# Kernel optimization log

Hardware: AMD Instinct MI355X
Metric: run time of the kernel (lower is better)

Reference implementation:

```python
"""Two layers of a chunk-causal hybrid encoder trunk with parallel gated token mixers.

Inputs:  x (BATCH, SEQ, D_MODEL) float32 residual stream; c (BATCH, D_MODEL) float32 per-sequence
         conditioning vector; per-layer parameters stacked along a leading DEPTH axis.
Output:  (BATCH, SEQ, D_MODEL) float32.

Each layer: adaLN-modulated RMSNorm -> ONE combined input projection whose columns are split among
(A) sliding-window GQA with ALiBi and per-head sinks, (B) S5 complex-diagonal MIMO state-space scan + GLU,
(C) multi-scale trailing-mean pooling mixer, their SiLU gate paths and the per-branch merge gates;
each branch is gated by its SiLU path, projected to D_MODEL, merged by per-channel sigmoid gates,
passed through one output projection and added to the residual with an adaLN gate.
"""
import math
import jax, jax.numpy as jnp
from jax import lax
import numpy as np

D_MODEL = 1024
BATCH = 8
SEQ = 4096
DEPTH = 2

CHUNK = 64
N_HEADS = 8
N_KV_HEADS = 2
HEAD_DIM = 64
Q_PER_KV = N_HEADS // N_KV_HEADS
WINDOW = 128
WIN_CHUNKS = WINDOW // CHUNK
ATT_W = N_HEADS * HEAD_DIM
KV_W = N_KV_HEADS * HEAD_DIM
SSM_W = 512
SSM_GROUP = 16
SSM_GROUPS = SSM_W // SSM_GROUP
SSM_STATE = 64
POOL_W = 512
POOL_WINDOWS = (2, 4, 8, 16)
POOL_GROUPS = len(POOL_WINDOWS)
POOL_GW = POOL_W // POOL_GROUPS
N_BRANCH = 3
SPLIT_SIZES = (ATT_W, KV_W, KV_W, SSM_W, POOL_W, ATT_W, SSM_W, POOL_W, N_BRANCH * D_MODEL)
IN_W = sum(SPLIT_SIZES)
EPS = 1e-6
NEG_INF = -1e30


def rmsnorm(x, g):
    xf = x.astype(jnp.float32)
    y = xf * lax.rsqrt(jnp.mean(xf * xf, axis=-1, keepdims=True) + EPS)
    return (y * g.astype(jnp.float32)).astype(x.dtype)


def alibi_slopes(n):
    return jnp.asarray([2.0 ** (-8.0 * (h + 1) / n) for h in range(n)], dtype=jnp.float32)


def window_attention(q, k, v, sinks):
    """Chunk-causal banded GQA: each query chunk reads its own chunk and WIN_CHUNKS earlier chunks.
    q (B,L,H,hd), k/v (B,L,Hkv,hd), sinks (H,) -> (B,L,H*hd)."""
    b, l = q.shape[:2]
    nc = l // CHUNK
    pad = WIN_CHUNKS * CHUNK
    nk = (WIN_CHUNKS + 1) * CHUNK
    kp = jnp.pad(k, ((0, 0), (pad, 0), (0, 0), (0, 0))).reshape(b, nc + WIN_CHUNKS, CHUNK, N_KV_HEADS, HEAD_DIM)
    vp = jnp.pad(v, ((0, 0), (pad, 0), (0, 0), (0, 0))).reshape(b, nc + WIN_CHUNKS, CHUNK, N_KV_HEADS, HEAD_DIM)
    kb = jnp.concatenate([kp[:, j:j + nc] for j in range(WIN_CHUNKS + 1)], axis=2)
    vb = jnp.concatenate([vp[:, j:j + nc] for j in range(WIN_CHUNKS + 1)], axis=2)
    qb = q.reshape(b, nc, CHUNK, N_KV_HEADS, Q_PER_KV, HEAD_DIM)
    s = jnp.einsum('bcqkgd,bcskd->bckgqs', qb, kb).astype(jnp.float32) * (1.0 / math.sqrt(HEAD_DIM))
    qi = jnp.arange(CHUNK)[:, None]
    kj = jnp.arange(nk)[None, :]
    dist = jnp.abs(qi + pad - kj).astype(jnp.float32)
    slopes = alibi_slopes(N_HEADS).reshape(N_KV_HEADS, Q_PER_KV)
    s = s - slopes[:, :, None, None] * dist[None, None]
    valid = (jnp.arange(nc)[:, None] * CHUNK + jnp.arange(nk)[None, :]) >= pad
    s = jnp.where(valid[None, :, None, None, None, :], s, NEG_INF)
    sink = jnp.broadcast_to(sinks.astype(jnp.float32).reshape(N_KV_HEADS, Q_PER_KV)[None, None, :, :, None, None],
                            s.shape[:-1] + (1,))
    p = jax.nn.softmax(jnp.concatenate([s, sink], axis=-1), axis=-1)[..., :-1]
    o = jnp.einsum('bckgqs,bcskd->bcqkgd', p.astype(v.dtype), vb)
    return o.reshape(b, l, ATT_W)


def s5_layer(u, a_re, a_im, log_dt, b_re, b_im, c_re, c_im, d_skip, w_glu, b_glu):
    """S5: per group of 16 channels one 64-dim complex diagonal state (MIMO), ZOH discretised,
    associative scan over positions, y = Re(C state) + D u, then GELU and GLU. u (B,L,SSM_W)."""
    b, l = u.shape[:2]
    uf = u.astype(jnp.float32)
    lam = lax.complex(a_re.astype(jnp.float32), a_im.astype(jnp.float32))
    dt = jnp.exp(log_dt.astype(jnp.float32))[:, None]
    lam_bar = jnp.exp(lam * dt)
    bmat = lax.complex(b_re.astype(jnp.float32), b_im.astype(jnp.float32))
    b_bar = ((lam_bar - 1.0) / lam)[..., None] * bmat
    ug = uf.reshape(b, l, SSM_GROUPS, SSM_GROUP).astype(jnp.complex64)
    bu = jnp.einsum('gpc,blgc->blgp', b_bar, ug)
    a = jnp.broadcast_to(lam_bar, bu.shape)

    def combine(e1, e2):
        a1, x1 = e1
        a2, x2 = e2
        return a1 * a2, a2 * x1 + x2

    _, states = lax.associative_scan(combine, (a, bu), axis=1)
    cmat = lax.complex(c_re.astype(jnp.float32), c_im.astype(jnp.float32))
    y = jnp.real(jnp.einsum('gcp,blgp->blgc', cmat, states)).reshape(b, l, SSM_W)
    y = y + d_skip.astype(jnp.float32) * uf
    y = jax.nn.gelu(y)
    y = y * jax.nn.sigmoid(y @ w_glu.astype(jnp.float32) + b_glu.astype(jnp.float32))
    return y.astype(u.dtype)


def multiscale_pool(u, w_pool, pool_scale):
    """Four channel groups: trailing mean over 2/4/8/16 positions (cumulative-sum form) minus the
    token, per-group linear map, per-channel scale. u (B,L,POOL_W)."""
    b, l = u.shape[:2]
    uf = u.astype(jnp.float32).reshape(b, l, POOL_GROUPS, POOL_GW)
    cs = jnp.concatenate([jnp.zeros((b, 1, POOL_GROUPS, POOL_GW), jnp.float32), jnp.cumsum(uf, axis=1)], axis=1)
    t = jnp.arange(l)
    pooled = []
    for gi, w in enumerate(POOL_WINDOWS):
        csp = jnp.pad(cs[:, :, gi], ((0, 0), (w - 1, 0), (0, 0)))
        ssum = csp[:, w:w + l] - csp[:, :l]
        cnt = jnp.minimum(t + 1, w).astype(jnp.float32)[None, :, None]
        pooled.append(ssum / cnt - uf[:, :, gi])
    pooled = jnp.stack(pooled, axis=2)
    y = jnp.einsum('blgi,gio->blgo', pooled, w_pool.astype(jnp.float32)).reshape(b, l, POOL_W)
    return (y * pool_scale.astype(jnp.float32)).astype(u.dtype)


def setup_inputs(seed: int = 0) -> dict:
    key = jax.random.key(seed)
    ks = jax.random.split(key, 32)
    f32 = jnp.float32
    nrm = lambda k, shape, s: jax.random.normal(k, shape, f32) * s
    D = D_MODEL
    n_idx = jnp.arange(SSM_STATE, dtype=f32)
    a_re = -0.5 * (1.0 + 0.02 * jax.random.normal(ks[6], (DEPTH, SSM_GROUPS, SSM_STATE), f32))
    a_im = math.pi * n_idx[None, None, :] + 0.02 * jax.random.normal(ks[7], (DEPTH, SSM_GROUPS, SSM_STATE), f32)
    log_dt = jax.random.uniform(ks[8], (DEPTH, SSM_GROUPS), f32, math.log(1e-3), math.log(1e-1))
    return {
        "x": nrm(ks[0], (BATCH, SEQ, D), 1.0),
        "c": nrm(ks[1], (BATCH, D), 1.0),
        "norm_g": 1.0 + nrm(ks[2], (DEPTH, D), 0.02),
        "w_ada": nrm(ks[3], (DEPTH, D, 3 * D), 0.5 * D ** -0.5),
        "b_ada": nrm(ks[4], (DEPTH, 3 * D), 0.02),
        "w_in": nrm(ks[5], (DEPTH, D, IN_W), D ** -0.5),
        "attn_sinks": nrm(ks[9], (DEPTH, N_HEADS), 0.5),
        "ssm_a_re": a_re,
        "ssm_a_im": a_im,
        "ssm_log_dt": log_dt,
        "ssm_b_re": nrm(ks[10], (DEPTH, SSM_GROUPS, SSM_STATE, SSM_GROUP), (2 * SSM_GROUP) ** -0.5),
        "ssm_b_im": nrm(ks[11], (DEPTH, SSM_GROUPS, SSM_STATE, SSM_GROUP), (2 * SSM_GROUP) ** -0.5),
        "ssm_c_re": nrm(ks[12], (DEPTH, SSM_GROUPS, SSM_GROUP, SSM_STATE), (2 * SSM_STATE) ** -0.5),
        "ssm_c_im": nrm(ks[13], (DEPTH, SSM_GROUPS, SSM_GROUP, SSM_STATE), (2 * SSM_STATE) ** -0.5),
        "ssm_d": nrm(ks[14], (DEPTH, SSM_W), 1.0),
        "w_glu": nrm(ks[15], (DEPTH, SSM_W, SSM_W), SSM_W ** -0.5),
        "b_glu": nrm(ks[16], (DEPTH, SSM_W), 0.02),
        "w_pool": nrm(ks[17], (DEPTH, POOL_GROUPS, POOL_GW, POOL_GW), POOL_GW ** -0.5),
        "pool_scale": 1.0 + nrm(ks[18], (DEPTH, POOL_W), 0.1),
        "w_br_att": nrm(ks[19], (DEPTH, ATT_W, D), ATT_W ** -0.5),
        "w_br_ssm": nrm(ks[20], (DEPTH, SSM_W, D), SSM_W ** -0.5),
        "w_br_pool": nrm(ks[21], (DEPTH, POOL_W, D), POOL_W ** -0.5),
        "w_out": nrm(ks[22], (DEPTH, D, D), D ** -0.5),
        "final_g": 1.0 + nrm(ks[23], (D,), 0.02),
    }


def reference(x, c, norm_g, w_ada, b_ada, w_in, attn_sinks, ssm_a_re, ssm_a_im, ssm_log_dt,
              ssm_b_re, ssm_b_im, ssm_c_re, ssm_c_im, ssm_d, w_glu, b_glu, w_pool, pool_scale,
              w_br_att, w_br_ssm, w_br_pool, w_out, final_g):
    b, l, _ = x.shape
    split_idx = [int(v) for v in np.cumsum(SPLIT_SIZES)[:-1]]
    c_act = jax.nn.silu(c)
    for li in range(DEPTH):
        mod = c_act @ w_ada[li] + b_ada[li]
        shift, scale, gate = jnp.split(mod, 3, axis=-1)
        h = rmsnorm(x, norm_g[li]) * (1.0 + scale[:, None, :]) + shift[:, None, :]
        proj = h @ w_in[li]
        q, k, v, u_ssm, u_pool, z_att, z_ssm, z_pool, g_logits = jnp.split(proj, split_idx, axis=-1)
        y_att = window_attention(q.reshape(b, l, N_HEADS, HEAD_DIM),
                                 k.reshape(b, l, N_KV_HEADS, HEAD_DIM),
                                 v.reshape(b, l, N_KV_HEADS, HEAD_DIM), attn_sinks[li]) * jax.nn.silu(z_att)
        y_ssm = s5_layer(u_ssm, ssm_a_re[li], ssm_a_im[li], ssm_log_dt[li], ssm_b_re[li], ssm_b_im[li],
                         ssm_c_re[li], ssm_c_im[li], ssm_d[li], w_glu[li], b_glu[li]) * jax.nn.silu(z_ssm)
        y_pool = multiscale_pool(u_pool, w_pool[li], pool_scale[li]) * jax.nn.silu(z_pool)
        gates = jax.nn.sigmoid(g_logits).reshape(b, l, N_BRANCH, D_MODEL)
        merged = (gates[:, :, 0] * (y_att @ w_br_att[li])
                  + gates[:, :, 1] * (y_ssm @ w_br_ssm[li])
                  + gates[:, :, 2] * (y_pool @ w_br_pool[li]))
        x = x + gate[:, None, :] * (merged @ w_out[li])
    return rmsnorm(x, final_g)
```

## Files before the change

kernel.hip:

```cpp
#include <hip/hip_runtime.h>
#include <cstdio>
#include <cstdint>

#define LAS __attribute__((address_space(3)))
typedef unsigned short bf16_t;
typedef _Float16 bf16x8 __attribute__((ext_vector_type(8)));
typedef float f32x4 __attribute__((ext_vector_type(4)));
typedef float f32x2 __attribute__((ext_vector_type(2)));
typedef unsigned u32x4 __attribute__((ext_vector_type(4)));
typedef unsigned u32x2 __attribute__((ext_vector_type(2)));
typedef _Float16 h16x2_t __attribute__((ext_vector_type(2)));

constexpr int NB = 8, SEQ = 4096, DM = 1024, MT = NB * SEQ, DEPTH = 2, INW = 6400;
constexpr float EPS = 1e-6f;
constexpr int NWAVES = 8, NTHR = 512;

constexpr size_t MiB = 1u << 20;
constexpr size_t WS_MODP = 1 * MiB;
constexpr size_t WS_SSMLP = 4 * MiB;
constexpr size_t WS_SSMT = 5 * MiB;
constexpr size_t WS_SSMTW = 7 * MiB;
constexpr size_t WS_WIN = 13 * MiB;
constexpr size_t WS_WGLU = WS_WIN + (size_t)INW * DM * 2;
constexpr size_t WS_WPOOL = WS_WGLU + 512 * 512 * 2;
// ... 328 lines not shown
                    acc[ai][1][m][1][j] = g1 * acc[ai][0][m][1][j] + (first ? 0.f : acc[ai][1][m][1][j]); }
                if (last) { float v[8];
#pragma unroll
                    for (int j = 0; j < 4; ++j) { v[j] = acc[ai][1][m][0][j]; v[4 + j] = acc[ai][1][m][1][j]; }
                    *(u32x4*)(MG + (size_t)(row0 + ai * 128 + m * 16) * 1024 + col0) = pack8(v); } }
    }
};
__device__ __forceinline__ f32x4 mod4(const float* modp, const float* b_ada, int li, int b, int j) {
    f32x4 s = *(const f32x4*)(b_ada + li * 3072 + j);
#pragma unroll
    for (int sl = 0; sl < 8; ++sl) s += *(const f32x4*)(modp + ((size_t)((sl * 2 + li) * 8 + b)) * 3072 + j);
    return s;
}
template <bool IN16> struct EpiOut {
    static constexpr bool PERM = true;
    const void* xin; bf16_t* xout; const float* modp; const float* b_ada; int li;
    __device__ __forceinline__ void operator()(const pg8::Acc& acc, const pg8::Unit& u, int wr, int wc, int fr, int fq) const {
        const int row0 = u.pm * 256 + wr * 64 + fr, col0 = u.pn * 256 + wc * 32 + 8 * fq; const int b = u.pm >> 4;
        f32x4 gt[2][2];
#pragma unroll
        for (int bj = 0; bj < 2; ++bj)
#pragma unroll
            for (int n = 0; n < 2; ++n) gt[bj][n] = mod4(modp, b_ada, li, b, 2048 + col0 + bj * 128 + n * 4);
#pragma unroll
        for (int ai = 0; ai < 2; ++ai) {
            f32x4 xv[4][2][2]; u32x4 xh[4][2];
#pragma unroll
            for (int m = 0; m < 4; ++m)
#pragma unroll
                for (int bj = 0; bj < 2; ++bj) { const size_t off = (size_t)(row0 + ai * 128 + m * 16) * 1024 + col0 + bj * 128;
                    if (IN16) xh[m][bj] = *(const u32x4*)((const bf16_t*)xin + off);
                    else { xv[m][bj][0] = *(const f32x4*)((const float*)xin + off); xv[m][bj][1] = *(const f32x4*)((const float*)xin + off + 4); } }
            EPI_FENCE();
#pragma unroll
            for (int m = 0; m < 4; ++m)
#pragma unroll
                for (int bj = 0; bj < 2; ++bj) { const size_t off = (size_t)(row0 + ai * 128 + m * 16) * 1024 + col0 + bj * 128; float x[8], v[8];
                    if (IN16) unpack8(xh[m][bj], x);
                    else {
#pragma unroll
                        for (int j = 0; j < 4; ++j) { x[j] = xv[m][bj][0][j]; x[4 + j] = xv[m][bj][1][j]; } }
#pragma unroll
                    for (int j = 0; j < 4; ++j) { v[j] = x[j] + gt[bj][0][j] * acc[ai][bj][m][0][j]; v[4 + j] = x[4 + j] + gt[bj][1][j] * acc[ai][bj][m][1][j]; }
                    *(u32x4*)(xout + off) = pack8(v); }
            EPI_FENCE();
        }
    }
};

__device__ __forceinline__ void transpose_item(const float* W, int ldw, bf16_t* WT, int ldt, int row_off, int koff, LAS float* scr, int kb, int nb, int lane, const float scl = 1.0f) {
    const int k0 = 64 * kb, n0 = 32 * nb;
#pragma unroll 8
    for (int i = 0; i < 32; ++i) { const int kk = 2 * i + (lane >> 5); scr[kk * 33 + (lane & 31)] = W[(size_t)(k0 + kk) * ldw + n0 + (lane & 31)] * scl; }
    LDS_WAIT();
    const int c = lane & 7;
#pragma unroll
    for (int j = 0; j < 4; ++j) { const int n = (lane >> 3) + 8 * j; const LAS float* s = scr + (8 * c) * 33 + n;
        u32x4 o; o.x = pk2(s[0 * 33], s[1 * 33]); o.y = pk2(s[2 * 33], s[3 * 33]); o.z = pk2(s[4 * 33], s[5 * 33]); o.w = pk2(s[6 * 33], s[7 * 33]);
        *(u32x4*)(WT + (size_t)(row_off + n0 + n) * ldt + koff + k0 + 8 * c) = o; }
    LDS_WAIT();
}
constexpr float GATE_PRESCALE = -1.4426950408889634f;
__device__ __forceinline__ void convert_item(const Ctx& cx, int li, int r, LAS float* scr, int lane) {
    unsigned char* ws = cx.ws + (size_t)li * WS_L1OFF;
    constexpr int I_IN = 16 * 200, I_GLU = 8 * 16, I_POOL = 32, I_BR = 8 * 32;
    if (r < I_IN) { const int nb = r % 200; if (nb < 40 || nb >= 56) transpose_item(cx.in(5) + (size_t)li * DM * INW, INW, (bf16_t*)(ws + WS_WIN), 1024, 0, 0, scr, r / 200, nb, lane, (nb >= 104) ? GATE_PRESCALE : 1.0f); return; } r -= I_IN;
    if (r < I_GLU) { transpose_item(cx.in(15) + (size_t)li * 512 * 512, 512, (bf16_t*)(ws + WS_WGLU), 512, 0, 0, scr, r / 16, r % 16, lane); return; } r -= I_GLU;
    if (r < I_POOL) return; r -= I_POOL;
    if (r < I_BR) { transpose_item(cx.in(19) + (size_t)li * 512 * 1024, 1024, (bf16_t*)(ws + WS_WBA), 512, 0, 0, scr, r / 32, r % 32, lane); return; } r -= I_BR;
    if (r < I_BR) { transpose_item(cx.in(20) + (size_t)li * 512 * 1024, 1024, (bf16_t*)(ws + WS_WBS), 512, 0, 0, scr, r / 32, r % 32, lane); return; } r -= I_BR;
    if (r < I_BR) { transpose_item(cx.in(21) + (size_t)li * 512 * 1024, 1024, (bf16_t*)(ws + WS_WBP), 512, 0, 0, scr, r / 32, r % 32, lane); return; } r -= I_BR;
    transpose_item(cx.in(22) + (size_t)li * 1024 * 1024, 1024, (bf16_t*)(ws + WS_WOUT), 1024, 0, 0, scr, r / 32, r % 32, lane);
}
constexpr int CONV_ITEMS = 16 * 200 + 8 * 16 + 32 + 3 * 8 * 32 + 16 * 32;

__device__ __forceinline__ void build_ssm_tables(const Params& p, const Ctx& cx, LAS unsigned char* lds) {
    LAS float* pw = (LAS float*)lds;
    LAS float* bbd = pw + 64 * 17 * 2;
    LAS float* ccd = bbd + 64 * 16 * 2;
    LAS double* cof = (LAS double*)(ccd + 16 * 64 * 2);
    LAS float* Kj = (LAS float*)(cof + 128);
    const int tid = cx.tid;
    for (int item = cx.bid; item < DEPTH * 256; item += cx.G) {
        const int li = item >> 8, g = (item >> 3) & 31, part = item & 7, lg = li * 32 + g;
        unsigned char* wl = cx.ws + (size_t)li * WS_L1OFF;
        const double dt = exp((double)cx.in(9)[lg]);
        __syncthreads();
        if (tid < 64) {
            const double are = (double)cx.in(7)[lg * 64 + tid], aim = (double)cx.in(8)[lg * 64 + tid];
            const double zr = are * dt, zi = aim * dt, er = exp(zr), cs = cos(zi), sn = sin(zi), sh = sin(0.5 * zi);
            const double nr = expm1(zr) * cs - 2.0 * sh * sh, ni = er * sn, den = are * are + aim * aim;
            cof[tid * 2] = (nr * are + ni * aim) / den; cof[tid * 2 + 1] = (ni * are - nr * aim) / den;
            const double lr = er * cs, lim = er * sn; double pr = 1.0, pi = 0.0;
            for (int j = 0; j <= 16; ++j) { pw[(tid * 17 + j) * 2] = (float)pr; pw[(tid * 17 + j) * 2 + 1] = (float)pi; if (j < 16) { const double t_ = pr * lr - pi * lim; pi = pr * lim + pi * lr; pr = t_; } }
            if ((tid >> 3) == part) {
                const double Lr = pr, Li = pi; double qr = Lr, qi = Li;
                for (int j = 1; j <= 16; ++j) { ((f32x2*)(wl + WS_SSMLP))[(size_t)(g * 64 + tid) * 16 + j - 1] = (f32x2){(float)qr, (float)qi}; const double t_ = qr * Lr - qi * Li; qi = qr * Li + qi * Lr; qr = t_; } } }
        for (int t = tid; t < 1024; t += NTHR) { const int c = t >> 6, pp = t & 63; ccd[t * 2] = cx.in(12)[(size_t)(lg * 16 + c) * 64 + pp]; ccd[t * 2 + 1] = cx.in(13)[(size_t)(lg * 16 + c) * 64 + pp]; }
        __syncthreads();
        const double sc = exp2(rint(-log2(dt)));
        if (tid == 0 && part == 0) ((float*)(wl + WS_SSMLP + 256 * 1024))[g] = (float)(1.0 / sc);
        for (int t = tid; t < 1024; t += NTHR) { const int pp = t >> 4; const double cr = cof[pp * 2] * sc, ci = cof[pp * 2 + 1] * sc;
            const double xr = (double)cx.in(10)[(size_t)(lg * 64) * 16 + t], xi = (double)cx.in(11)[(size_t)(lg * 64) * 16 + t];
            bbd[t * 2] = (float)(cr * xr - ci * xi); bbd[t * 2 + 1] = (float)(cr * xi + ci * xr); }
        __syncthreads();
        for (int t = tid; t < 4096; t += NTHR) { const int j = t >> 8, co = (t >> 4) & 15, ci = t & 15;
            float a = 0.f;
            if (j <= 2 * part + 1) {
#pragma unroll 4
                for (int pp = 0; pp < 64; ++pp) { const float cr = ccd[(co * 64 + pp) * 2], cim = ccd[(co * 64 + pp) * 2 + 1], pr = pw[(pp * 17 + j) * 2], pi = pw[(pp * 17 + j) * 2 + 1];
                    const float gr = cr * pr - cim * pi, gi = cr * pi + cim * pr; a += gr * bbd[(pp * 16 + ci) * 2] - gi * bbd[(pp * 16 + ci) * 2 + 1]; } }
            Kj[t] = a; }
        __syncthreads();
        bf16_t* TW = (bf16_t*)(wl + WS_SSMTW) + (size_t)(g * 256 + part * 32) * 384;
        for (int t = tid; t < 32 * 48; t += NTHR) { const int rr = t / 48, ch = t % 48; const int s = 2 * part + (rr >> 4), co = rr & 15; float v[8];
            if (ch < 32) { const int sp = ch >> 1, ci0 = (ch & 1) * 8;
#pragma unroll
                for (int jj = 0; jj < 8; ++jj) v[jj] = (sp <= s) ? Kj[((s - sp) * 16 + co) * 16 + ci0 + jj] : 0.f; }
            else { const int k0 = (ch - 32) * 8;
#pragma unroll
                for (int jj = 0; jj < 8; ++jj) { const int kp = k0 + jj, pp = 8 * (kp >> 4) + 2 * ((kp >> 2) & 3) + ((kp & 3) >> 1);
                    const float cr = ccd[(co * 64 + pp) * 2], cim = ccd[(co * 64 + pp) * 2 + 1], pr = pw[(pp * 17 + s + 1) * 2], pi = pw[(pp * 17 + s + 1) * 2 + 1];
                    v[jj] = (kp & 1) ? -(cr * pi + cim * pr) : (cr * pr - cim * pi); } }
            *(u32x4*)(TW + (size_t)rr * 384 + ch * 8) = pack8(v); }
        bf16_t* WSM = (bf16_t*)(wl + WS_SSMT) + (size_t)(g * 128 + part * 16) * 256;
        for (int t = tid; t < 16 * 32; t += NTHR) { const int rr = t >> 5, ch = t & 31; const int pp = 8 * part + 2 * (rr >> 2) + ((rr & 3) >> 1), sp = ch >> 1, c0 = (ch & 1) * 8;
            const float pr = pw[(pp * 17 + 15 - sp) * 2], pi = pw[(pp * 17 + 15 - sp) * 2 + 1]; float v[8];
#pragma unroll
            for (int jj = 0; jj < 8; ++jj) { const float br = bbd[(pp * 16 + c0 + jj) * 2], bi = bbd[(pp * 16 + c0 + jj) * 2 + 1]; v[jj] = (rr & 1) ? (pr * bi + pi * br) : (pr * br - pi * bi); }
            *(u32x4*)(WSM + (size_t)rr * 256 + ch * 8) = pack8(v); }
    }
    __syncthreads();
}

template <int CTRL> __device__ __forceinline__ float dppf(float old, float v) {
    return __builtin_bit_cast(float, __builtin_amdgcn_update_dpp(__builtin_bit_cast(int, old), __builtin_bit_cast(int, v), CTRL, 0xF, 0xF, false));
}
#define SSM_KS(D, L) do { _Pragma("unroll") for (int st = 0; st < 2; ++st) { const float yr = dppf<0x110 + D>(0.f, x[st].x), yi = dppf<0x110 + D>(0.f, x[st].y); \
        x[st].x += L[st].x * yr - L[st].y * yi; x[st].y += L[st].x * yi + L[st].y * yr; } } while (0)

__device__ __forceinline__ void ssm_fast_unit(const Params& p, const Ctx& cx, int li, int unit, LAS unsigned char* lds) {
    const int tid = cx.tid, lane = tid & 63, w = __builtin_amdgcn_readfirstlane(tid >> 6), q = lane >> 4, i = lane & 15;
    const int b = unit >> 5, g = unit & 31;
    constexpr int NTL = 4, PASS_TOK = NTL * 256;
    LAS unsigned char* UL = lds; LAS unsigned char* XL = lds + NTL * 16 * 528;
    const bf16_t* US = (const bf16_t*)(cx.ws + WS_US) + (size_t)(b * 32 + g) * SEQ * 16;
    bf16_t* YO = (bf16_t*)(cx.ws + WS_H) + (size_t)(b * 64 + g) * SEQ * 16;
    LAS unsigned char* YL = XL + NTL * 16 * 272;
    const int s0 = w, s1 = 15 - w;
    const bf16_t* TW0 = (const bf16_t*)(cx.ws + (size_t)li * WS_L1OFF + WS_SSMTW) + (size_t)(g * 256 + 16 * s0 + i) * 384 + 8 * q;
    const bf16_t* TW1 = (const bf16_t*)(cx.ws + (size_t)li * WS_L1OFF + WS_SSMTW) + (size_t)(g * 256 + 16 * s1 + i) * 384 + 8 * q;
    const f32x2* LP = (const f32x2*)(cx.ws + (size_t)li * WS_L1OFF + WS_SSMLP) + (size_t)(g * 64 + 8 * w + 2 * q) * 16;
    u32x4 ureg[NTL];
#pragma unroll
    for (int it = 0; it < NTL; ++it) { const int id = it * NTHR + tid; ureg[it] = *(const u32x4*)(US + (size_t)id * 8); }
    bf16x8 T0[4], T1[8], X0[4], X1[4];
#pragma unroll
    for (int ks = 0; ks < 4; ++ks) T0[ks] = *(const bf16x8*)(TW0 + 32 * ks);
#pragma unroll
    for (int ks = 0; ks < 8; ++ks) T1[ks] = *(const bf16x8*)(TW1 + 32 * ks);
#pragma unroll
    for (int k2 = 0; k2 < 4; ++k2) { X0[k2] = *(const bf16x8*)(TW0 + 256 + 32 * k2); X1[k2] = *(const bf16x8*)(TW1 + 256 + 32 * k2); }
    f32x2 l1[2], l2[2], l4[2], l8[2], lc[2], carry[2];
#pragma unroll
    for (int st = 0; st < 2; ++st) { l1[st] = LP[st * 16 + 0]; l2[st] = LP[st * 16 + 1]; l4[st] = LP[st * 16 + 3]; l8[st] = LP[st * 16 + 7]; lc[st] = LP[st * 16 + i]; carry[st] = (f32x2){0.f, 0.f}; }
    const f32x4 dsk = *(const f32x4*)(cx.in(14) + li * 512 + g * 16 + 4 * q);
    const float isc = ((const float*)(cx.ws + (size_t)li * WS_L1OFF + WS_SSMLP + 256 * 1024))[g];
    const int bperm_src = ((lane & 48) | 15) * 4;
#pragma unroll 1
    for (int half = 0; half < SEQ / PASS_TOK; ++half) {
        int tid_ = tid, i_ = i, q_ = q; asm volatile("" : "+v"(tid_), "+v"(i_), "+v"(q_));
#define tid tid_
#define i i_
#define q q_
#pragma unroll
        for (int it = 0; it < NTL; ++it) { const int id = it * NTHR + tid, tok = id >> 1, hf = id & 1; *(LAS u32x4*)(UL + (tok >> 4) * 528 + (tok & 15) * 32 + hf * 16) = ureg[it]; }
        if (half + 1 < SEQ / PASS_TOK) {
#pragma unroll
            for (int it = 0; it < NTL; ++it) { const int id = it * NTHR + tid; ureg[it] = *(const u32x4*)(US + (size_t)(half + 1) * PASS_TOK * 16 + (size_t)id * 8); } }
        bf16x8 Af[8];
        { const bf16_t* wsm = (const bf16_t*)(cx.ws + (size_t)li * WS_L1OFF + WS_SSMT) + (size_t)(g * 128 + 16 * w + i) * 256 + 8 * q;
#pragma unroll
          for (int ks = 0; ks < 8; ++ks) Af[ks] = *(const bf16x8*)(wsm + 32 * ks); }
        __syncthreads();
        {
#pragma unroll
            for (int nt = 0; nt < NTL; ++nt) {
                f32x4 acc = (f32x4){0.f, 0.f, 0.f, 0.f};
#pragma unroll
                for (int ks = 0; ks < 8; ++ks) { const bf16x8 Bf = *(const LAS bf16x8*)(UL + (16 * nt + i) * 528 + (2 * ks + (q >> 1)) * 32 + (q & 1) * 16);
                    acc = __builtin_amdgcn_mfma_f32_16x16x32_f16(Af[ks], Bf, acc, 0, 0, 0); }
                f32x2 x[2] = {(f32x2){acc[0], acc[1]}, (f32x2){acc[2], acc[3]}};
                SSM_KS(1, l1); SSM_KS(2, l2); SSM_KS(4, l4); SSM_KS(8, l8);
                float xp[4];
#pragma unroll
                for (int st = 0; st < 2; ++st) {
                    x[st].x += lc[st].x * carry[st].x - lc[st].y * carry[st].y; x[st].y += lc[st].x * carry[st].y + lc[st].y * carry[st].x;
                    xp[2 * st] = dppf<0x111>(carry[st].x, x[st].x); xp[2 * st + 1] = dppf<0x111>(carry[st].y, x[st].y); }
#pragma unroll
                for (int st = 0; st < 2; ++st) {
                    carry[st].x = __int_as_float(__builtin_amdgcn_ds_bpermute(bperm_src, __float_as_int(x[st].x)));
                    carry[st].y = __int_as_float(__builtin_amdgcn_ds_bpermute(bperm_src, __float_as_int(x[st].y))); }
                *(LAS u32x2*)(XL + (16 * nt + i) * 272 + (16 * w + 4 * q) * 2) = (u32x2){pk2(xp[0], xp[1]), pk2(xp[2], xp[3])};
                __builtin_amdgcn_sched_barrier(0);
            }
        }
        __syncthreads();
        {
            f32x4 a2[2][NTL];
#pragma unroll
            for (int mt = 0; mt < 2; ++mt)
#pragma unroll
                for (int nt = 0; nt < NTL; ++nt) a2[mt][nt] = (f32x4){0.f, 0.f, 0.f, 0.f};
#pragma unroll
            for (int ks = 0; ks < 8; ++ks) if (2 * ks <= s1) {
                const LAS unsigned char* bp = UL + i * 528 + (2 * ks + (q >> 1)) * 32 + (q & 1) * 16;
                const bool both = (ks < 4) && (2 * ks <= s0);
#pragma unroll
                for (int nt = 0; nt < NTL; ++nt) { const bf16x8 Bf = *(const LAS bf16x8*)(bp + nt * 16 * 528);
                    a2[1][nt] = __builtin_amdgcn_mfma_f32_16x16x32_f16(T1[ks], Bf, a2[1][nt], 0, 0, 0);
                    if (both) a2[0][nt] = __builtin_amdgcn_mfma_f32_16x16x32_f16(T0[ks < 4 ? ks : 0], Bf, a2[0][nt], 0, 0, 0); }
                __builtin_amdgcn_sched_barrier(0); }
#pragma unroll
            for (int k2 = 0; k2 < 4; ++k2) {
                const LAS unsigned char* bp = XL + i * 272 + (32 * k2 + 8 * q) * 2;
#pragma unroll
                for (int nt = 0; nt < NTL; ++nt) { const bf16x8 Bf = *(const LAS bf16x8*)(bp + nt * 16 * 272);
                    a2[0][nt] = __builtin_amdgcn_mfma_f32_16x16x32_f16(X0[k2], Bf, a2[0][nt], 0, 0, 0); a2[1][nt] = __builtin_amdgcn_mfma_f32_16x16x32_f16(X1[k2], Bf, a2[1][nt], 0, 0, 0); }
                __builtin_amdgcn_sched_barrier(0); }
#pragma unroll
            for (int mt = 0; mt < 2; ++mt)
#pragma unroll
                for (int nt = 0; nt < NTL; ++nt) { const int s = mt ? s1 : s0, n = 16 * nt + i;
                    const u32x2 uw = *(const LAS u32x2*)(UL + n * 528 + s * 32 + (4 * q) * 2);
                    const float y0 = gelu_tanh(a2[mt][nt][0] * isc + dsk[0] * bf_lo(uw.x)), y1 = gelu_tanh(a2[mt][nt][1] * isc + dsk[1] * bf_hi(uw.x));
                    const float y2 = gelu_tanh(a2[mt][nt][2] * isc + dsk[2] * bf_lo(uw.y)), y3 = gelu_tanh(a2[mt][nt][3] * isc + dsk[3] * bf_hi(uw.y));
                    *(LAS u32x2*)(YL + (n * 16 + s) * 32 + 8 * q) = (u32x2){pk2(y0, y1), pk2(y2, y3)};
                    __builtin_amdgcn_sched_barrier(0); }
        }
        __syncthreads();
#pragma unroll
        for (int it = 0; it < NTL; ++it) { const int id = it * NTHR + tid; *(u32x4*)(YO + (size_t)half * PASS_TOK * 16 + (size_t)id * 8) = *(const LAS u32x4*)(YL + id * 16); }
#undef tid
#undef i
#undef q
    }
}

__device__ __forceinline__ void fold_pool_item(const Ctx& cx, int item, LAS unsigned char* lds) {
    const int tid = cx.tid, li = item >> 5, g = (item >> 3) & 3, kb = item & 7;
    LAS float* wp = (LAS float*)lds;
    LAS float* win = (LAS float*)(lds + 65536);
    const float* wps = cx.in(17) + (size_t)(li * 4 + g) * 128 * 128;
    const float* wis = cx.in(5) + ((size_t)li * DM + kb * 128) * INW + 1280 + g * 128;
#pragma unroll
    for (int it = 0; it < 8; ++it) { const int id = it * NTHR + tid; *(LAS f32x4*)(wp + id * 4) = *(const f32x4*)(wps + id * 4); }
#pragma unroll
    for (int it = 0; it < 8; ++it) { const int id = it * NTHR + tid, kk = id >> 5, i4 = id & 31; *(LAS f32x4*)(win + kk * 128 + i4 * 4) = *(const f32x4*)(wis + (size_t)kk * INW + i4 * 4); }
    __syncthreads();
    const int o = tid & 127, kh = tid >> 7;
    float acc[32];
#pragma unroll
    for (int kk = 0; kk < 32; ++kk) acc[kk] = 0.f;
#pragma unroll 2
    for (int i = 0; i < 128; i += 4) {
        const float a0 = wp[(i + 0) * 128 + o], a1 = wp[(i + 1) * 128 + o], a2 = wp[(i + 2) * 128 + o], a3 = wp[(i + 3) * 128 + o];
#pragma unroll
        for (int kk = 0; kk < 32; ++kk) { const f32x4 wv = *(const LAS f32x4*)(win + (kh * 32 + kk) * 128 + i); acc[kk] += wv.x * a0 + wv.y * a1 + wv.z * a2 + wv.w * a3; }
    }
    bf16_t* dst = (bf16_t*)(cx.ws + (size_t)li * WS_L1OFF + WS_WIN) + (size_t)(1280 + g * 128 + o) * 1024 + kb * 128 + kh * 32;
#pragma unroll
    for (int oc = 0; oc < 4; ++oc) { float v[8];
#pragma unroll
        for (int j = 0; j < 8; ++j) v[j] = acc[8 * oc + j];
        *(u32x4*)(dst + 8 * oc) = pack8(v); }
    __syncthreads();
}

__device__ __forceinline__ void phase_prologue(const Params& p, const Ctx& cx, LAS unsigned char* lds) {
    const int tid = cx.tid, lane = tid & 63, wave = tid >> 6;
    const int G = cx.G, gw = cx.bid * NWAVES + wave, ngw = G * NWAVES, gtid = cx.bid * NTHR + tid, ngt = G * NTHR;
    LAS float* sc = (LAS float*)(lds + 69632);
    build_ssm_tables(p, cx, lds);
    for (int item = cx.bid; item < DEPTH * 4 * 8; item += G) fold_pool_item(cx, item, lds);
    for (int i = tid; i < NB * DM; i += NTHR) sc[i] = siluf_(cx.in(1)[i]);
    __syncthreads();
    float* modp = (float*)(cx.ws + WS_MODP);
    LAS float* scr = (LAS float*)(lds + wave * 8704);
    constexpr int MOD_ITEMS = 2 * 48 * 8;
    for (int it = gw; it < MOD_ITEMS + DEPTH * CONV_ITEMS; it += ngw) {
        if (it < MOD_ITEMS) {
            const int li = it / 384, r = it % 384, jg = r >> 3, sl = r & 7, j = jg * 64 + lane;
            const float* w = cx.in(3) + ((size_t)li * DM + sl * 128) * 3072 + j;
            float a[8];
#pragma unroll
            for (int b = 0; b < 8; ++b) a[b] = 0.f;
#pragma unroll 16
            for (int k = 0; k < 128; ++k) { const float wv = w[(size_t)k * 3072];
#pragma unroll
                for (int b = 0; b < 8; ++b) a[b] += sc[b * DM + sl * 128 + k] * wv; }
#pragma unroll
            for (int b = 0; b < 8; ++b) modp[((size_t)((sl * 2 + li) * 8 + b)) * 3072 + j] = a[b];
        } else { const int r = it - MOD_ITEMS; const int li = (r >= CONV_ITEMS) ? 1 : 0; convert_item(cx, li, r - li * CONV_ITEMS, scr, lane); }
    }
}

template <bool IN16> __device__ __forceinline__ void load_row(const void* xin_, int r, int lane, f32x4 (&v)[4]) {
    if (IN16) { const u32x2* xr = (const u32x2*)((const bf16_t*)xin_ + (size_t)r * DM) + lane;
#pragma unroll
        for (int j = 0; j < 4; ++j) { const u32x2 w = xr[64 * j]; v[j] = (f32x4){bf_lo(w.x), bf_hi(w.x), bf_lo(w.y), bf_hi(w.y)}; } }
    else { const f32x4* xr = (const f32x4*)((const float*)xin_ + (size_t)r * DM) + lane;
#pragma unroll
        for (int j = 0; j < 4; ++j) v[j] = xr[64 * j]; }
}
__device__ __forceinline__ float row_ssq(const f32x4 (&v)[4]) { float s = 0.f;
#pragma unroll
    for (int j = 0; j < 4; ++j) s += (v[j].x * v[j].x + v[j].y * v[j].y) + (v[j].z * v[j].z + v[j].w * v[j].w);
    return s; }
template <bool IN16> struct RawRow;
template <> struct RawRow<true>  { u32x2 w[4]; };
template <> struct RawRow<false> { f32x4 w[4]; };
__device__ __forceinline__ void load_raw(const void* xin_, int r, int lane, RawRow<true>& x) { const u32x2* xr = (const u32x2*)((const bf16_t*)xin_ + (size_t)r * DM) + lane;
#pragma unroll
    for (int j = 0; j < 4; ++j) x.w[j] = xr[64 * j]; }
__device__ __forceinline__ void load_raw(const void* xin_, int r, int lane, RawRow<false>& x) { const f32x4* xr = (const f32x4*)((const float*)xin_ + (size_t)r * DM) + lane;
#pragma unroll
    for (int j = 0; j < 4; ++j) x.w[j] = xr[64 * j]; }
__device__ __forceinline__ void cvt_raw(const RawRow<true>& x, f32x4 (&v)[4]) {
#pragma unroll
    for (int j = 0; j < 4; ++j) v[j] = (f32x4){bf_lo(x.w[j].x), bf_hi(x.w[j].x), bf_lo(x.w[j].y), bf_hi(x.w[j].y)}; }
__device__ __forceinline__ void cvt_raw(const RawRow<false>& x, f32x4 (&v)[4]) {
#pragma unroll
    for (int j = 0; j < 4; ++j) v[j] = x.w[j]; }
#define NORM_LOAD4(X, rr) do { _Pragma("unroll") for (int k_ = 0; k_ < 4; ++k_) load_raw(xin_, ((rr) + k_ < r1) ? (rr) + k_ : r1 - 1, lane, X[k_]); } while (0)
template <bool IN16> __device__ __forceinline__ void phase_norm(const Params& p, const Ctx& cx, int li, const void* xin_) {
    const int tid = cx.tid, lane = tid & 63, wave = tid >> 6;
    const int G = cx.G, gw = cx.jb() * NWAVES + wave, ngw = G * NWAVES;
    const int rpw = (MT + ngw - 1) / ngw; const int r0 = gw * rpw, r1 = (r0 + rpw < MT) ? r0 + rpw : MT;
    const float* modp = (const float*)(cx.ws + WS_MODP); const float* b_ada = cx.in(4); const float* ng = cx.in(2) + li * DM;
    bf16_t* H = (bf16_t*)(cx.ws + WS_H);
    int cb = -1; f32x4 ca[4], cs[4];
    RawRow<IN16> A[4], B[4];
#define NORM_PROC4(X, rr) do { const int b_ = (rr) >> 12;        \
        if (b_ != cb) { cb = b_; _Pragma("unroll") for (int j = 0; j < 4; ++j) { const int col = 4 * lane + 256 * j; const f32x4 g4 = *(const f32x4*)(ng + col); \
            const f32x4 sh = mod4(modp, b_ada, li, b_, col), scl = mod4(modp, b_ada, li, b_, 1024 + col); ca[j] = g4 * (scl + 1.0f); cs[j] = sh; } } \
        f32x4 v[4][4]; float s[4]; \
        _Pragma("unroll") for (int k = 0; k < 4; ++k) { cvt_raw(X[k], v[k]); s[k] = row_ssq(v[k]); } \
        _Pragma("unroll") for (int o = 1; o < 64; o <<= 1) { _Pragma("unroll") for (int k = 0; k < 4; ++k) s[k] += __shfl_xor(s[k], o); } \
        _Pragma("unroll") for (int k = 0; k < 4; ++k) if ((rr) + k < r1) { const float rstd = 1.0f / sqrtf(s[k] * (1.0f / DM) + EPS); \
            u32x2* o8 = (u32x2*)(H + (size_t)((rr) + k) * DM) + lane; \
            _Pragma("unroll") for (int j = 0; j < 4; ++j) { const f32x4 h = v[k][j] * rstd * ca[j] + cs[j]; o8[64 * j] = (u32x2){pk2(h.x, h.y), pk2(h.z, h.w)}; } } } while (0)
    if (r0 < r1) NORM_LOAD4(A, r0);
    for (int r = r0; r < r1; r += 8) {
        if (r + 4 < r1) NORM_LOAD4(B, r + 4);
        NORM_PROC4(A, r);
        if (r + 8 < r1) NORM_LOAD4(A, r + 8);
        if (r + 4 < r1) NORM_PROC4(B, r + 4);
    }
#undef NORM_PROC4
}
__device__ __forceinline__ void phase_final(const Params& p, const Ctx& cx) {
    const int tid = cx.tid, lane = tid & 63, wave = tid >> 6;
    const int G = cx.G, gw = cx.jb() * NWAVES + wave, ngw = G * NWAVES;
    const float* fg = cx.in(23); const void* xin_ = (const void*)(cx.ws + WS_X16);
    f32x4 g4[4];
#pragma unroll
    for (int j = 0; j < 4; ++j) g4[j] = *(const f32x4*)(fg + 4 * lane + 256 * j);
    const int rpw = (MT + ngw - 1) / ngw; const int r0 = gw * rpw, r1 = (r0 + rpw < MT) ? r0 + rpw : MT;
    RawRow<true> A[4], B[4];
#define FIN_PROC4(X, rr) do { f32x4 v[4][4]; float s[4]; \
        _Pragma("unroll") for (int k = 0; k < 4; ++k) { cvt_raw(X[k], v[k]); s[k] = row_ssq(v[k]); } \
        _Pragma("unroll") for (int o = 1; o < 64; o <<= 1) { _Pragma("unroll") for (int k = 0; k < 4; ++k) s[k] += __shfl_xor(s[k], o); } \
        _Pragma("unroll") for (int k = 0; k < 4; ++k) if ((rr) + k < r1) { const float rstd = 1.0f / sqrtf(s[k] * (1.0f / DM) + EPS); \
            f32x4* orow = (f32x4*)(cx.out() + (size_t)((rr) + k) * DM) + lane; \
            _Pragma("unroll") for (int j = 0; j < 4; ++j) orow[64 * j] = v[k][j] * rstd * g4[j]; } } while (0)
    if (r0 < r1) NORM_LOAD4(A, r0);
    for (int r = r0; r < r1; r += 8) {
        if (r + 4 < r1) NORM_LOAD4(B, r + 4);
        FIN_PROC4(A, r);
        if (r + 8 < r1) NORM_LOAD4(A, r + 8);
        if (r + 4 < r1) FIN_PROC4(B, r + 4);
    }
#undef FIN_PROC4
}
#undef NORM_LOAD4


typedef float f32x16 __attribute__((ext_vector_type(16)));
__device__ __forceinline__ void attn_fast_unit(const Params& p, const Ctx& cx, int li, int unit, LAS unsigned char* lds) {
    const int tid = cx.tid, lane = tid & 63, w = __builtin_amdgcn_readfirstlane(tid >> 6), r = lane & 31, hh = lane >> 5;
    const int b = unit >> 7, chunk = (unit >> 1) & 63, kvh = unit & 1;
    const int qh = w & 1, h = kvh * 4 + (w >> 1);
    LAS unsigned char* KL = lds; LAS unsigned char* VL = lds + 27648;
    const bf16_t* KV = (const bf16_t*)(cx.ws + WS_KV);
#pragma unroll
    for (int it = 0; it < 3; ++it) { const int idx = it * NTHR + tid, key = idx >> 3, pc = idx & 7, kabs = (chunk - 2) * 64 + key;
        u32x4 kw = (u32x4){0u, 0u, 0u, 0u}, vw = (u32x4){0u, 0u, 0u, 0u};
        if (kabs >= 0) { const size_t row = (size_t)b * SEQ + kabs; kw = *(const u32x4*)(KV + row * 256 + kvh * 64 + pc * 8); vw = *(const u32x4*)(KV + row * 256 + 128 + kvh * 64 + pc * 8); }
        *(LAS u32x4*)(KL + key * 144 + pc * 16) = kw;
        const int pos = (key & ~12) | ((key & 4) << 1) | ((key & 8) >> 1);
        LAS unsigned short* vt = (LAS unsigned short*)(VL + (8 * pc) * 400 + pos * 2);
        vt[0 * 200] = (unsigned short)(vw.x & 0xffffu); vt[1 * 200] = (unsigned short)(vw.x >> 16); vt[2 * 200] = (unsigned short)(vw.y & 0xffffu); vt[3 * 200] = (unsigned short)(vw.y >> 16);
        vt[4 * 200] = (unsigned short)(vw.z & 0xffffu); vt[5 * 200] = (unsigned short)(vw.z >> 16); vt[6 * 200] = (unsigned short)(vw.w & 0xffffu); vt[7 * 200] = (unsigned short)(vw.w >> 16); }
    const size_t qrow = (size_t)b * SEQ + chunk * 64 + 32 * qh + r;
    bf16_t* qp = (bf16_t*)(cx.ws + WS_Q) + qrow * 512 + h * 64;
    bf16x8 qf[4];
#pragma unroll
    for (int ds = 0; ds < 4; ++ds) qf[ds] = *(const bf16x8*)(qp + 16 * ds + 8 * hh);
    const bf16_t* zp = (const bf16_t*)(cx.ws + WS_ZA) + qrow * 512 + h * 64;
    u32x2 zw8[2][4];
#pragma unroll
    for (int dt = 0; dt < 2; ++dt)
#pragma unroll
        for (int g4 = 0; g4 < 4; ++g4) zw8[dt][g4] = *(const u32x2*)(zp + 32 * dt + 8 * g4 + 4 * hh);
    __syncthreads();
    const int t0 = (chunk >= 2) ? 0 : (2 - chunk) * 2;
    f32x16 S[6];
#pragma unroll
    for (int t = 0; t < 6; ++t) {
#pragma unroll
        for (int e = 0; e < 16; ++e) S[t][e] = 0.f;
        if (t >= t0) {
#pragma unroll
            for (int ds = 0; ds < 4; ++ds) { const bf16x8 kf = *(const LAS bf16x8*)(KL + (32 * t + r) * 144 + (16 * ds + 8 * hh) * 2);
                S[t] = __builtin_amdgcn_mfma_f32_32x32x16_f16(kf, qf[ds], S[t], 0, 0, 0); } }
    }
    constexpr float LOG2E = 1.4426950408889634f;
    const float c1 = 0.125f * LOG2E, c2 = exp2f(-(float)(h + 1)) * LOG2E, sink2 = cx.in(6)[li * 8 + h] * LOG2E;
    const float vq = (float)(128 + 32 * qh + r - 4 * hh);
    float m = sink2;
#pragma unroll
    for (int t = 0; t < 6; ++t)
#pragma unroll
        for (int e = 0; e < 16; ++e) { const float kc = (float)(32 * t + (e & 3) + 8 * (e >> 2));
            float s = S[t][e] * c1 - c2 * fabsf(vq - kc); if (t < t0) s = -1e30f; S[t][e] = s; m = fmaxf(m, s); }
    m = fmaxf(m, __shfl_xor(m, 32));
    float l = 0.f;
#pragma unroll
    for (int t = 0; t < 6; ++t)
#pragma unroll
        for (int e = 0; e < 16; ++e) { const float pe = __builtin_amdgcn_exp2f(S[t][e] - m); S[t][e] = pe; l += pe; }
    l += __shfl_xor(l, 32); l += __builtin_amdgcn_exp2f(sink2 - m);
    f32x16 O[2];
#pragma unroll
    for (int dt = 0; dt < 2; ++dt)
#pragma unroll
        for (int e = 0; e < 16; ++e) O[dt][e] = 0.f;
#pragma unroll
    for (int t = 0; t < 6; ++t) if (t >= t0) {
#pragma unroll
        for (int s = 0; s < 2; ++s) {
            const u32x4 pw = (u32x4){pk2(S[t][8 * s + 0], S[t][8 * s + 1]), pk2(S[t][8 * s + 2], S[t][8 * s + 3]), pk2(S[t][8 * s + 4], S[t][8 * s + 5]), pk2(S[t][8 * s + 6], S[t][8 * s + 7])};
            const bf16x8 pf = __builtin_bit_cast(bf16x8, pw);
#pragma unroll
            for (int dt = 0; dt < 2; ++dt) { const bf16x8 vf = *(const LAS bf16x8*)(VL + (32 * dt + r) * 400 + (32 * t + 16 * s + 8 * hh) * 2);
                O[dt] = __builtin_amdgcn_mfma_f32_32x32x16_f16(vf, pf, O[dt], 0, 0, 0); } } }
    const float inv = 1.0f / l;
#pragma unroll
    for (int dt = 0; dt < 2; ++dt)
#pragma unroll
        for (int g4 = 0; g4 < 4; ++g4) { const int d0 = 32 * dt + 8 * g4 + 4 * hh; const u32x2 zw = zw8[dt][g4];
            const float y0 = O[dt][4 * g4 + 0] * inv * siluf_(bf_lo(zw.x)), y1 = O[dt][4 * g4 + 1] * inv * siluf_(bf_hi(zw.x)), y2 = O[dt][4 * g4 + 2] * inv * siluf_(bf_lo(zw.y)), y3 = O[dt][4 * g4 + 3] * inv * siluf_(bf_hi(zw.y));
            *(u32x2*)(qp + d0) = (u32x2){pk2(y0, y1), pk2(y2, y3)}; }
    __syncthreads();
}

template <int W> __device__ __forceinline__ void pool_run(const bf16_t* UP, const bf16_t* ZP, bf16_t* PO, size_t row0, int t0, int col, float ps0, float ps1) {
    constexpr int R = 16, H = W - 1, N = R + H;
// ... 217 lines not shown
```

Baseline: 1.701 ms.

## Rebalance SSM table build and pool-fold setup, simplify norm row loops

The SSM kernel-table loop now has each thread compute eight output columns with vectorized LDS reads. It also mirrors the part ordering for the second layer to balance per-block work. The pool-weight fold is split into four times as many smaller items, so more blocks share the setup work and each keeps fewer accumulators. The norm and final-norm phases drop their double-buffered prefetch of raw rows in favour of a simple four-row loop. That simpler loop may lose load/compute overlap in those memory-bound phases.

```diff
diff --git a/kernel.hip b/kernel.hip
--- a/kernel.hip
+++ b/kernel.hip
@@ -434,7 +434,7 @@
     LAS float* Kj = (LAS float*)(cof + 128);
     const int tid = cx.tid;
     for (int item = cx.bid; item < DEPTH * 256; item += cx.G) {
-        const int li = item >> 8, g = (item >> 3) & 31, part = item & 7, lg = li * 32 + g;
+        const int li = item >> 8, g = (item >> 3) & 31, part = li ? 7 - (item & 7) : (item & 7), lg = li * 32 + g;
         unsigned char* wl = cx.ws + (size_t)li * WS_L1OFF;
         const double dt = exp((double)cx.in(9)[lg]);
         __syncthreads();
@@ -456,13 +456,19 @@
             const double xr = (double)cx.in(10)[(size_t)(lg * 64) * 16 + t], xi = (double)cx.in(11)[(size_t)(lg * 64) * 16 + t];
             bbd[t * 2] = (float)(cr * xr - ci * xi); bbd[t * 2 + 1] = (float)(cr * xi + ci * xr); }
         __syncthreads();
-        for (int t = tid; t < 4096; t += NTHR) { const int j = t >> 8, co = (t >> 4) & 15, ci = t & 15;
-            float a = 0.f;
+        {
+            const int j = tid >> 5, co = (tid >> 1) & 15, ci0 = (tid & 1) * 8;
+            float a[8];
+#pragma unroll
+            for (int q = 0; q < 8; ++q) a[q] = 0.f;
             if (j <= 2 * part + 1) {
-#pragma unroll 4
-                for (int pp = 0; pp < 64; ++pp) { const float cr = ccd[(co * 64 + pp) * 2], cim = ccd[(co * 64 + pp) * 2 + 1], pr = pw[(pp * 17 + j) * 2], pi = pw[(pp * 17 + j) * 2 + 1];
-                    const float gr = cr * pr - cim * pi, gi = cr * pi + cim * pr; a += gr * bbd[(pp * 16 + ci) * 2] - gi * bbd[(pp * 16 + ci) * 2 + 1]; } }
-            Kj[t] = a; }
+#pragma unroll 2
+                for (int pp = 0; pp < 64; ++pp) { const f32x2 cc = *(const LAS f32x2*)(ccd + (co * 64 + pp) * 2), pq = *(const LAS f32x2*)(pw + (pp * 17 + j) * 2);
+                    const float gr = cc.x * pq.x - cc.y * pq.y, gi = cc.x * pq.y + cc.y * pq.x;
+                    const LAS f32x4* bb = (const LAS f32x4*)(bbd + (pp * 16 + ci0) * 2);
+#pragma unroll
+                    for (int q = 0; q < 4; ++q) { const f32x4 v = bb[q]; a[2 * q] += gr * v.x - gi * v.y; a[2 * q + 1] += gr * v.z - gi * v.w; } } }
+            *(LAS f32x4*)(Kj + (j * 16 + co) * 16 + ci0) = (f32x4){a[0], a[1], a[2], a[3]}; *(LAS f32x4*)(Kj + (j * 16 + co) * 16 + ci0 + 4) = (f32x4){a[4], a[5], a[6], a[7]}; }
         __syncthreads();
         bf16_t* TW = (bf16_t*)(wl + WS_SSMTW) + (size_t)(g * 256 + part * 32) * 384;
         for (int t = tid; t < 32 * 48; t += NTHR) { const int rr = t / 48, ch = t % 48; const int s = 2 * part + (rr >> 4), co = rr & 15; float v[8];
@@ -599,33 +605,29 @@
     }
 }
 
-__device__ __forceinline__ void fold_pool_item(const Ctx& cx, int item, LAS unsigned char* lds) {
-    const int tid = cx.tid, li = item >> 5, g = (item >> 3) & 3, kb = item & 7;
+__device__ __forceinline__ void fold_pool_item(const Ctx& cx, int item4, LAS unsigned char* lds) {
+    const int tid = cx.tid, item = item4 >> 2, qt = item4 & 3, li = item >> 5, g = (item >> 3) & 3, kb = item & 7;
     LAS float* wp = (LAS float*)lds;
     LAS float* win = (LAS float*)(lds + 65536);
     const float* wps = cx.in(17) + (size_t)(li * 4 + g) * 128 * 128;
-    const float* wis = cx.in(5) + ((size_t)li * DM + kb * 128) * INW + 1280 + g * 128;
+    const float* wis = cx.in(5) + ((size_t)li * DM + kb * 128 + qt * 32) * INW + 1280 + g * 128;
 #pragma unroll
     for (int it = 0; it < 8; ++it) { const int id = it * NTHR + tid; *(LAS f32x4*)(wp + id * 4) = *(const f32x4*)(wps + id * 4); }
 #pragma unroll
-    for (int it = 0; it < 8; ++it) { const int id = it * NTHR + tid, kk = id >> 5, i4 = id & 31; *(LAS f32x4*)(win + kk * 128 + i4 * 4) = *(const f32x4*)(wis + (size_t)kk * INW + i4 * 4); }
+    for (int it = 0; it < 2; ++it) { const int id = it * NTHR + tid, kk = id >> 5, i4 = id & 31; *(LAS f32x4*)(win + kk * 128 + i4 * 4) = *(const f32x4*)(wis + (size_t)kk * INW + i4 * 4); }
     __syncthreads();
     const int o = tid & 127, kh = tid >> 7;
-    float acc[32];
-#pragma unroll
-    for (int kk = 0; kk < 32; ++kk) acc[kk] = 0.f;
-#pragma unroll 2
+    float acc[8];
+#pragma unroll
+    for (int kk = 0; kk < 8; ++kk) acc[kk] = 0.f;
+#pragma unroll 4
     for (int i = 0; i < 128; i += 4) {
         const float a0 = wp[(i + 0) * 128 + o], a1 = wp[(i + 1) * 128 + o], a2 = wp[(i + 2) * 128 + o], a3 = wp[(i + 3) * 128 + o];
 #pragma unroll
-        for (int kk = 0; kk < 32; ++kk) { const f32x4 wv = *(const LAS f32x4*)(win + (kh * 32 + kk) * 128 + i); acc[kk] += wv.x * a0 + wv.y * a1 + wv.z * a2 + wv.w * a3; }
-    }
-    bf16_t* dst = (bf16_t*)(cx.ws + (size_t)li * WS_L1OFF + WS_WIN) + (size_t)(1280 + g * 128 + o) * 1024 + kb * 128 + kh * 32;
-#pragma unroll
-    for (int oc = 0; oc < 4; ++oc) { float v[8];
-#pragma unroll
-        for (int j = 0; j < 8; ++j) v[j] = acc[8 * oc + j];
-        *(u32x4*)(dst + 8 * oc) = pack8(v); }
+        for (int kk = 0; kk < 8; ++kk) { const f32x4 wv = *(const LAS f32x4*)(win + (kh * 8 + kk) * 128 + i); acc[kk] += wv.x * a0 + wv.y * a1 + wv.z * a2 + wv.w * a3; }
+    }
+    bf16_t* dst = (bf16_t*)(cx.ws + (size_t)li * WS_L1OFF + WS_WIN) + (size_t)(1280 + g * 128 + o) * 1024 + kb * 128 + qt * 32 + kh * 8;
+    *(u32x4*)dst = pack8(acc);
     __syncthreads();
 }
 
@@ -634,7 +636,7 @@
     const int G = cx.G, gw = cx.bid * NWAVES + wave, ngw = G * NWAVES, gtid = cx.bid * NTHR + tid, ngt = G * NTHR;
     LAS float* sc = (LAS float*)(lds + 69632);
     build_ssm_tables(p, cx, lds);
-    for (int item = cx.bid; item < DEPTH * 4 * 8; item += G) fold_pool_item(cx, item, lds);
+    for (int item = cx.bid; item < DEPTH * 4 * 8 * 4; item += G) fold_pool_item(cx, item, lds);
     for (int i = tid; i < NB * DM; i += NTHR) sc[i] = siluf_(cx.in(1)[i]);
     __syncthreads();
     float* modp = (float*)(cx.ws + WS_MODP);
@@ -669,22 +671,6 @@
 #pragma unroll
     for (int j = 0; j < 4; ++j) s += (v[j].x * v[j].x + v[j].y * v[j].y) + (v[j].z * v[j].z + v[j].w * v[j].w);
     return s; }
-template <bool IN16> struct RawRow;
-template <> struct RawRow<true>  { u32x2 w[4]; };
-template <> struct RawRow<false> { f32x4 w[4]; };
-__device__ __forceinline__ void load_raw(const void* xin_, int r, int lane, RawRow<true>& x) { const u32x2* xr = (const u32x2*)((const bf16_t*)xin_ + (size_t)r * DM) + lane;
-#pragma unroll
-    for (int j = 0; j < 4; ++j) x.w[j] = xr[64 * j]; }
-__device__ __forceinline__ void load_raw(const void* xin_, int r, int lane, RawRow<false>& x) { const f32x4* xr = (const f32x4*)((const float*)xin_ + (size_t)r * DM) + lane;
-#pragma unroll
-    for (int j = 0; j < 4; ++j) x.w[j] = xr[64 * j]; }
-__device__ __forceinline__ void cvt_raw(const RawRow<true>& x, f32x4 (&v)[4]) {
-#pragma unroll
-    for (int j = 0; j < 4; ++j) v[j] = (f32x4){bf_lo(x.w[j].x), bf_hi(x.w[j].x), bf_lo(x.w[j].y), bf_hi(x.w[j].y)}; }
-__device__ __forceinline__ void cvt_raw(const RawRow<false>& x, f32x4 (&v)[4]) {
-#pragma unroll
-    for (int j = 0; j < 4; ++j) v[j] = x.w[j]; }
-#define NORM_LOAD4(X, rr) do { _Pragma("unroll") for (int k_ = 0; k_ < 4; ++k_) load_raw(xin_, ((rr) + k_ < r1) ? (rr) + k_ : r1 - 1, lane, X[k_]); } while (0)
 template <bool IN16> __device__ __forceinline__ void phase_norm(const Params& p, const Ctx& cx, int li, const void* xin_) {
     const int tid = cx.tid, lane = tid & 63, wave = tid >> 6;
     const int G = cx.G, gw = cx.jb() * NWAVES + wave, ngw = G * NWAVES;
@@ -692,50 +678,53 @@
     const float* modp = (const float*)(cx.ws + WS_MODP); const float* b_ada = cx.in(4); const float* ng = cx.in(2) + li * DM;
     bf16_t* H = (bf16_t*)(cx.ws + WS_H);
     int cb = -1; f32x4 ca[4], cs[4];
-    RawRow<IN16> A[4], B[4];
-#define NORM_PROC4(X, rr) do { const int b_ = (rr) >> 12;        \
-        if (b_ != cb) { cb = b_; _Pragma("unroll") for (int j = 0; j < 4; ++j) { const int col = 4 * lane + 256 * j; const f32x4 g4 = *(const f32x4*)(ng + col); \
-            const f32x4 sh = mod4(modp, b_ada, li, b_, col), scl = mod4(modp, b_ada, li, b_, 1024 + col); ca[j] = g4 * (scl + 1.0f); cs[j] = sh; } } \
-        f32x4 v[4][4]; float s[4]; \
-        _Pragma("unroll") for (int k = 0; k < 4; ++k) { cvt_raw(X[k], v[k]); s[k] = row_ssq(v[k]); } \
-        _Pragma("unroll") for (int o = 1; o < 64; o <<= 1) { _Pragma("unroll") for (int k = 0; k < 4; ++k) s[k] += __shfl_xor(s[k], o); } \
-        _Pragma("unroll") for (int k = 0; k < 4; ++k) if ((rr) + k < r1) { const float rstd = 1.0f / sqrtf(s[k] * (1.0f / DM) + EPS); \
-            u32x2* o8 = (u32x2*)(H + (size_t)((rr) + k) * DM) + lane; \
-            _Pragma("unroll") for (int j = 0; j < 4; ++j) { const f32x4 h = v[k][j] * rstd * ca[j] + cs[j]; o8[64 * j] = (u32x2){pk2(h.x, h.y), pk2(h.z, h.w)}; } } } while (0)
-    if (r0 < r1) NORM_LOAD4(A, r0);
-    for (int r = r0; r < r1; r += 8) {
-        if (r + 4 < r1) NORM_LOAD4(B, r + 4);
-        NORM_PROC4(A, r);
-        if (r + 8 < r1) NORM_LOAD4(A, r + 8);
-        if (r + 4 < r1) NORM_PROC4(B, r + 4);
-    }
-#undef NORM_PROC4
+    for (int r = r0; r < r1; r += 4) {
+        const int b = r >> 12;
+        if (b != cb) { cb = b;
+#pragma unroll
+            for (int j = 0; j < 4; ++j) { const int col = 4 * lane + 256 * j; const f32x4 g4 = *(const f32x4*)(ng + col);
+                const f32x4 sh = mod4(modp, b_ada, li, b, col), scl = mod4(modp, b_ada, li, b, 1024 + col); ca[j] = g4 * (scl + 1.0f); cs[j] = sh; } }
+        f32x4 v[4][4]; float s[4];
+#pragma unroll
+        for (int k = 0; k < 4; ++k) load_row<IN16>(xin_, (r + k < r1) ? r + k : r1 - 1, lane, v[k]);
+#pragma unroll
+        for (int k = 0; k < 4; ++k) s[k] = row_ssq(v[k]);
+#pragma unroll
+        for (int o = 1; o < 64; o <<= 1) {
+#pragma unroll
+            for (int k = 0; k < 4; ++k) s[k] += __shfl_xor(s[k], o); }
+#pragma unroll
+        for (int k = 0; k < 4; ++k) if (r + k < r1) { const float rstd = 1.0f / sqrtf(s[k] * (1.0f / DM) + EPS);
+            u32x2* o8 = (u32x2*)(H + (size_t)(r + k) * DM) + lane;
+#pragma unroll
+            for (int j = 0; j < 4; ++j) { const f32x4 h = v[k][j] * rstd * ca[j] + cs[j]; o8[64 * j] = (u32x2){pk2(h.x, h.y), pk2(h.z, h.w)}; } }
+    }
 }
 __device__ __forceinline__ void phase_final(const Params& p, const Ctx& cx) {
     const int tid = cx.tid, lane = tid & 63, wave = tid >> 6;
     const int G = cx.G, gw = cx.jb() * NWAVES + wave, ngw = G * NWAVES;
-    const float* fg = cx.in(23); const void* xin_ = (const void*)(cx.ws + WS_X16);
+    const float* fg = cx.in(23);
     f32x4 g4[4];
 #pragma unroll
     for (int j = 0; j < 4; ++j) g4[j] = *(const f32x4*)(fg + 4 * lane + 256 * j);
     const int rpw = (MT + ngw - 1) / ngw; const int r0 = gw * rpw, r1 = (r0 + rpw < MT) ? r0 + rpw : MT;
-    RawRow<true> A[4], B[4];
-#define FIN_PROC4(X, rr) do { f32x4 v[4][4]; float s[4]; \
-        _Pragma("unroll") for (int k = 0; k < 4; ++k) { cvt_raw(X[k], v[k]); s[k] = row_ssq(v[k]); } \
-        _Pragma("unroll") for (int o = 1; o < 64; o <<= 1) { _Pragma("unroll") for (int k = 0; k < 4; ++k) s[k] += __shfl_xor(s[k], o); } \
-        _Pragma("unroll") for (int k = 0; k < 4; ++k) if ((rr) + k < r1) { const float rstd = 1.0f / sqrtf(s[k] * (1.0f / DM) + EPS); \
-            f32x4* orow = (f32x4*)(cx.out() + (size_t)((rr) + k) * DM) + lane; \
-            _Pragma("unroll") for (int j = 0; j < 4; ++j) orow[64 * j] = v[k][j] * rstd * g4[j]; } } while (0)
-    if (r0 < r1) NORM_LOAD4(A, r0);
-    for (int r = r0; r < r1; r += 8) {
-        if (r + 4 < r1) NORM_LOAD4(B, r + 4);
-        FIN_PROC4(A, r);
-        if (r + 8 < r1) NORM_LOAD4(A, r + 8);
-        if (r + 4 < r1) FIN_PROC4(B, r + 4);
-    }
-#undef FIN_PROC4
-}
-#undef NORM_LOAD4
+    for (int r = r0; r < r1; r += 4) {
+        f32x4 v[4][4]; float s[4];
+#pragma unroll
+        for (int k = 0; k < 4; ++k) load_row<true>(cx.ws + WS_X16, (r + k < r1) ? r + k : r1 - 1, lane, v[k]);
+#pragma unroll
+        for (int k = 0; k < 4; ++k) s[k] = row_ssq(v[k]);
+#pragma unroll
+        for (int o = 1; o < 64; o <<= 1) {
+#pragma unroll
+            for (int k = 0; k < 4; ++k) s[k] += __shfl_xor(s[k], o); }
+#pragma unroll
+        for (int k = 0; k < 4; ++k) if (r + k < r1) { const float rstd = 1.0f / sqrtf(s[k] * (1.0f / DM) + EPS);
+            f32x4* orow = (f32x4*)(cx.out() + (size_t)(r + k) * DM) + lane;
+#pragma unroll
+            for (int j = 0; j < 4; ++j) orow[64 * j] = v[k][j] * rstd * g4[j]; }
+    }
+}
 
 
 typedef float f32x16 __attribute__((ext_vector_type(16)));
```

New measurement: 1.653 ms. -2.8%, faster.
